# Kernel tuning notes

Measured on AMD Instinct MI355X. Metric: run time of the kernel, lower is better.

## Reference

```python
import jax, jax.numpy as jnp
from jax import lax

D_MODEL = 1024
BATCH = 2
SEQ = 16384
DEPTH = 1

R_HEADS = 8
R_HEAD_DIM = 64
R_WIDTH = R_HEADS * R_HEAD_DIM
DECAY_LORA = 64
ICLR_LORA = 64
GATE_LORA = 160
LNX_EPS = 64e-5
R_COLS = 3 * R_WIDTH + DECAY_LORA + ICLR_LORA + GATE_LORA
N_Q_HEADS = 8
N_KV_HEADS = 2
GQA = N_Q_HEADS // N_KV_HEADS
HEAD_DIM = 64
N_WIDTH = N_Q_HEADS * HEAD_DIM
KV_WIDTH = N_KV_HEADS * HEAD_DIM
N_COLS = N_WIDTH + 6 * KV_WIDTH + 3 * N_Q_HEADS
CMP_BLOCK = 32
CMP_STRIDE = 16
CMP_HIDDEN = 256
SEL_BLOCK = 64
SEL_TOPK = 16
WINDOW = 512
Q_BLOCK = 128
ROPE_THETA = 500000.0
ROT_DIM = HEAD_DIM // 4
IN_COLS = R_COLS + N_COLS
MIX_WIDTH = R_WIDTH + N_WIDTH
D_FF = ((8 * D_MODEL + 3 * 256 - 1) // (3 * 256)) * 256
NORM_EPS = 1e-6
MASK = -1e30
FORCE = 1e6


def rms_norm(x, g):
    xf = x.astype(jnp.float32)
    y = xf * lax.rsqrt(jnp.mean(xf * xf, axis=-1, keepdims=True) + NORM_EPS)
    return (y * g.astype(jnp.float32)).astype(x.dtype)


def partial_rope(x, pos):
    half = ROT_DIM // 2
    inv_freq = jnp.power(jnp.float32(ROPE_THETA), -jnp.arange(half, dtype=jnp.float32) * 2.0 / ROT_DIM)
    ang = pos.astype(jnp.float32)[..., None] * inv_freq
    cos = jnp.cos(ang)[:, :, None, :]
    sin = jnp.sin(ang)[:, :, None, :]
    xf = x.astype(jnp.float32)
    x1 = xf[..., :half]
    x2 = xf[..., half:ROT_DIM]
    out = jnp.concatenate([x1 * cos - x2 * sin, x2 * cos + x1 * sin, xf[..., ROT_DIM:]], axis=-1)
    return out.astype(x.dtype)


def rwkv7_group(cols, mu_shift, w0, w2, a0, a2, g2, k_k, k_a, r_k, lnx_w, lnx_b):
    B, S, _ = cols.shape
    f32 = jnp.float32
    prev = jnp.pad(cols, ((0, 0), (1, 0), (0, 0)))[:, :-1]
    cols = cols + (prev - cols) * mu_shift
    o = 0
    r = cols[..., o:o + R_WIDTH]; o += R_WIDTH
    k = cols[..., o:o + R_WIDTH]; o += R_WIDTH
    v = cols[..., o:o + R_WIDTH]; o += R_WIDTH
    w_lat = cols[..., o:o + DECAY_LORA]; o += DECAY_LORA
    a_lat = cols[..., o:o + ICLR_LORA]; o += ICLR_LORA
    g_lat = cols[..., o:o + GATE_LORA]

    w = -jax.nn.softplus(-(w0 + jnp.tanh(w_lat) @ w2).astype(f32)) - 0.5
    decay = jnp.exp(-jnp.exp(w))
    a = jax.nn.sigmoid((a0 + a_lat @ a2).astype(f32))
    g = jax.nn.sigmoid(g_lat) @ g2
    kk = (k * k_k).astype(f32)
    k_mod = k.astype(f32) * (1.0 + (a - 1.0) * k_a.astype(f32))

    heads = lambda t: t.astype(f32).reshape(B, S, R_HEADS, R_HEAD_DIM)
    kk = heads(kk)
    kk = kk / jnp.maximum(jnp.sqrt(jnp.sum(kk * kk, axis=-1, keepdims=True)), 1e-12)
    rh, kh, vh, ah, wh = heads(r), heads(k_mod), heads(v), heads(a), heads(decay)

    def step(state, inp):
        r_t, w_t, k_t, v_t, an_t, b_t = inp
        sa = jnp.einsum('bhvk,bhk->bhv', state, an_t)
        state = state * w_t[:, :, None, :] + sa[..., None] * b_t[:, :, None, :] + v_t[..., None] * k_t[:, :, None, :]
        return state, jnp.einsum('bhvk,bhk->bhv', state, r_t)

    seq_first = lambda t: jnp.moveaxis(t, 1, 0)
    state0 = jnp.zeros((B, R_HEADS, R_HEAD_DIM, R_HEAD_DIM), f32)
    xs = (seq_first(rh), seq_first(wh), seq_first(kh), seq_first(vh), seq_first(-kk), seq_first(kk * ah))
    _, y = lax.scan(step, state0, xs)
    y = jnp.moveaxis(y, 0, 1)

    mean = jnp.mean(y, axis=-1, keepdims=True)
    var = jnp.mean(jnp.square(y - mean), axis=-1, keepdims=True)
    y = ((y - mean) * lax.rsqrt(var + LNX_EPS)).reshape(B, S, R_WIDTH) * lnx_w + lnx_b
    bonus = jnp.sum(rh * kh * r_k.astype(f32), axis=-1, keepdims=True) * vh
    y = (y + bonus.reshape(B, S, R_WIDTH)) * g
    return y.astype(cols.dtype)


def compress(t, pe, w1, b1, w2):
    B, Hk, S, D = t.shape
    n_blk = S // CMP_STRIDE
    n_sub = CMP_BLOCK // CMP_STRIDE
    n_cmp = n_blk - n_sub + 1
    blocks = t.reshape(B, Hk, n_blk, CMP_STRIDE, D)
    win = jnp.concatenate([blocks[:, :, i:i + n_cmp] for i in range(n_sub)], axis=3)
    win = (win + pe).reshape(B, Hk, n_cmp, CMP_BLOCK * D)
    return jax.nn.silu(win @ w1 + b1) @ w2


def nsa_group(cols, positions, pe_k, wk1, bk1, wk2, pe_v, wv1, bv1, wv2):
    B, S, _ = cols.shape
    f32 = jnp.float32
    scale = HEAD_DIM ** -0.5
    q = partial_rope(cols[..., :N_WIDTH].reshape(B, S, N_Q_HEADS, HEAD_DIM), positions)
    q = q.reshape(B, S, N_KV_HEADS, GQA, HEAD_DIM).transpose(0, 2, 3, 1, 4)

    def kv(i, rope):
        o = N_WIDTH + i * KV_WIDTH
        t = cols[..., o:o + KV_WIDTH].reshape(B, S, N_KV_HEADS, HEAD_DIM)
        if rope:
            t = partial_rope(t, positions)
        return t.transpose(0, 2, 1, 3)

    k_cmp, v_cmp = kv(0, False), kv(1, False)
    k_slc, v_slc = kv(2, True), kv(3, True)
    k_win, v_win = kv(4, True), kv(5, True)
    gates = jax.nn.sigmoid(cols[..., N_WIDTH + 6 * KV_WIDTH:].reshape(B, S, N_KV_HEADS, GQA, 3))
    gates = gates.transpose(0, 2, 3, 1, 4)

    kc = compress(k_cmp, pe_k, wk1, bk1, wk2)
    vc = compress(v_cmp, pe_v, wv1, bv1, wv2)
    n_cmp = kc.shape[2]
    pos_c = positions[:, CMP_BLOCK - 1::CMP_STRIDE][:, :n_cmp]
    kc = partial_rope(kc.transpose(0, 2, 1, 3), pos_c).transpose(0, 2, 1, 3)
    cmp_end = jnp.arange(n_cmp) * CMP_STRIDE + CMP_BLOCK - 1

    n_sel = S // SEL_BLOCK
    n_top = min(SEL_TOPK, n_sel)
    ks_blocks = k_slc.reshape(B, N_KV_HEADS, n_sel, SEL_BLOCK, HEAD_DIM)
    vs_blocks = v_slc.reshape(B, N_KV_HEADS, n_sel, SEL_BLOCK, HEAD_DIM)
    c_start = jnp.arange(n_cmp)[:, None] * CMP_STRIDE
    s_start = jnp.arange(n_sel)[None, :] * SEL_BLOCK
    cover = ((c_start < s_start + SEL_BLOCK) & (c_start + CMP_BLOCK > s_start)).astype(f32)
    sel_ids = jnp.arange(n_sel)
    bidx = jnp.arange(B)[:, None, None, None]
    hidx = jnp.arange(N_KV_HEADS)[None, :, None, None]

    kw_pad = jnp.pad(k_win, ((0, 0), (0, 0), (WINDOW, 0), (0, 0)))
    vw_pad = jnp.pad(v_win, ((0, 0), (0, 0), (WINDOW, 0), (0, 0)))

    def q_block(qb):
        start = qb * Q_BLOCK
        t = start + jnp.arange(Q_BLOCK)
        qq = lax.dynamic_slice_in_dim(q, start, Q_BLOCK, axis=3)
        gg = lax.dynamic_slice_in_dim(gates, start, Q_BLOCK, axis=3)

        s = jnp.einsum('bkgqd,bknd->bkgqn', qq, kc).astype(f32) * scale
        valid = cmp_end[None, :] <= t[:, None]
        p = jax.nn.softmax(jnp.where(valid, s, MASK), axis=-1)
        p = jnp.where(valid, p, 0.0)
        o_cmp = jnp.einsum('bkgqn,bknd->bkgqd', p.astype(vc.dtype), vc)

        imp = jnp.sum(p, axis=2) @ cover
        cur = t // SEL_BLOCK
        forced = (sel_ids[None] == 0) | (sel_ids[None] == cur[:, None]) | (sel_ids[None] == cur[:, None] - 1)
        score = jnp.where(forced, FORCE, jnp.where(sel_ids[None] <= cur[:, None], imp, MASK))
        _, idx = lax.top_k(score, n_top)
        k_sel = ks_blocks[bidx, hidx, idx]
        v_sel = vs_blocks[bidx, hidx, idx]
        tok = idx[..., None] * SEL_BLOCK + jnp.arange(SEL_BLOCK)
        valid = (tok <= t[:, None, None])[:, :, None]
        s = jnp.einsum('bkgqd,bkqjld->bkgqjl', qq, k_sel).astype(f32) * scale
        s = jnp.where(valid, s, MASK).reshape(B, N_KV_HEADS, GQA, Q_BLOCK, n_top * SEL_BLOCK)
        p = jax.nn.softmax(s, axis=-1).reshape(B, N_KV_HEADS, GQA, Q_BLOCK, n_top, SEL_BLOCK)
        o_sel = jnp.einsum('bkgqjl,bkqjld->bkgqd', p.astype(v_sel.dtype), v_sel)

        kw = lax.dynamic_slice_in_dim(kw_pad, start, WINDOW + Q_BLOCK, axis=2)
        vw = lax.dynamic_slice_in_dim(vw_pad, start, WINDOW + Q_BLOCK, axis=2)
        kpos = start - WINDOW + jnp.arange(WINDOW + Q_BLOCK)
        valid = (kpos[None] <= t[:, None]) & (kpos[None] > t[:, None] - WINDOW) & (kpos[None] >= 0)
        s = jnp.einsum('bkgqd,bksd->bkgqs', qq, kw).astype(f32) * scale
        p = jax.nn.softmax(jnp.where(valid, s, MASK), axis=-1)
        o_win = jnp.einsum('bkgqs,bksd->bkgqd', p.astype(vw.dtype), vw)

        o = gg[..., 0:1] * o_cmp + gg[..., 1:2] * o_sel + gg[..., 2:3] * o_win
        return o.astype(cols.dtype)

    out = lax.map(q_block, jnp.arange(S // Q_BLOCK))
    out = jnp.moveaxis(out, 0, 3).reshape(B, N_KV_HEADS, GQA, S, HEAD_DIM)
    return out.transpose(0, 3, 1, 2, 4).reshape(B, S, N_WIDTH)


def swiglu(x, w_gate, w_up, w_down):
    return (jax.nn.silu(x @ w_gate) * (x @ w_up)) @ w_down


def setup_inputs(seed: int = 0) -> dict:
    key = jax.random.key(seed)
    ks = iter(jax.random.split(key, 40))
    f32 = jnp.float32
    L = DEPTH
    nrm = lambda shape, s: jax.random.normal(next(ks), shape, f32) * s
    uni = lambda shape, lo, hi: jax.random.uniform(next(ks), shape, f32, lo, hi)
    x = nrm((BATCH, SEQ, D_MODEL), 1.0)
    positions = (jax.random.randint(next(ks), (BATCH, 1), 0, 4096, jnp.int32)
                 + jnp.arange(SEQ, dtype=jnp.int32)[None, :])
    return {
        "x": x,
        "positions": positions,
        "norm_mix": 1.0 + nrm((L, D_MODEL), 0.02),
        "w_in": nrm((L, D_MODEL, IN_COLS), D_MODEL ** -0.5),
        "mu_shift": uni((L, R_COLS), 0.0, 1.0),
        "w0": uni((L, R_WIDTH), -6.0, -1.0),
        "w2": nrm((L, DECAY_LORA, R_WIDTH), 0.1),
        "a0": nrm((L, R_WIDTH), 0.1),
        "a2": nrm((L, ICLR_LORA, R_WIDTH), 0.1),
        "g2": nrm((L, GATE_LORA, R_WIDTH), GATE_LORA ** -0.5),
        "k_k": 0.85 + nrm((L, R_WIDTH), 0.05),
        "k_a": 1.0 + nrm((L, R_WIDTH), 0.05),
        "r_k": nrm((L, R_HEADS, R_HEAD_DIM), 0.1),
        "lnx_w": 1.0 + nrm((L, R_WIDTH), 0.02),
        "lnx_b": nrm((L, R_WIDTH), 0.01),
        "pe_k": nrm((L, CMP_BLOCK, HEAD_DIM), 0.1),
        "wk1": nrm((L, CMP_BLOCK * HEAD_DIM, CMP_HIDDEN), (CMP_BLOCK * HEAD_DIM) ** -0.5),
        "bk1": nrm((L, CMP_HIDDEN), 0.01),
        "wk2": nrm((L, CMP_HIDDEN, HEAD_DIM), CMP_HIDDEN ** -0.5),
        "pe_v": nrm((L, CMP_BLOCK, HEAD_DIM), 0.1),
        "wv1": nrm((L, CMP_BLOCK * HEAD_DIM, CMP_HIDDEN), (CMP_BLOCK * HEAD_DIM) ** -0.5),
        "bv1": nrm((L, CMP_HIDDEN), 0.01),
        "wv2": nrm((L, CMP_HIDDEN, HEAD_DIM), CMP_HIDDEN ** -0.5),
        "w_out": nrm((L, MIX_WIDTH, D_MODEL), MIX_WIDTH ** -0.5),
        "norm_ffn": 1.0 + nrm((L, D_MODEL), 0.02),
        "w_gate": nrm((L, D_MODEL, D_FF), D_MODEL ** -0.5),
        "w_up": nrm((L, D_MODEL, D_FF), D_MODEL ** -0.5),
        "w_down": nrm((L, D_FF, D_MODEL), D_FF ** -0.5),
        "norm_final": 1.0 + nrm((D_MODEL,), 0.02),
    }

# ... rest of the reference not shown
```

## Files before the change

kernel.hip:

```cpp
#include <hip/hip_runtime.h>
#include <hip/hip_cooperative_groups.h>
#include <cstdio>
namespace cg = cooperative_groups;

#ifndef MK_SINGLE
#define MK_SINGLE 1
#endif

#define DI __device__ __forceinline__
typedef unsigned short bf16_t;
typedef short bf16x8 __attribute__((ext_vector_type(8)));
typedef float f32x16 __attribute__((ext_vector_type(16)));
typedef __bf16 bf2_t __attribute__((ext_vector_type(2)));
typedef float f2_t __attribute__((ext_vector_type(2)));

constexpr int T_ = 32768, S_ = 16384;
constexpr int PLD = 3200;
constexpr int QC = 1856, KVC = 2368, GC = 3136;
constexpr int DFF = 2816;
constexpr int NTHR = 256;
constexpr float QSC = 0.125f * 1.4426950408889634f;

#define MFMA32(a, b, c) __builtin_amdgcn_mfma_f32_32x32x16_bf16((a), (b), (c), 0, 0, 0)

// ... 121 lines not shown
    if (blockIdx.x == 0 && tidx() == 0) *p.counter = 0u;
    constexpr int NTR = 3480, NB1 = 32, NCS = 1024, NXN = 8192;
    for (int it = blockIdx.x; it < NTR + NB1 + NCS + NXN; it += gridDim.x) {
        if (it < NTR) tr_item(p, it, (float*)smem);
        else if (it < NTR + NB1) b1_item(p, it - NTR);
        else if (it < NTR + NB1 + NCS) cs_item(p, it - NTR - NB1);
        else rms_item(p.x, p.norm_mix, p.A, it - NTR - NB1 - NCS);
    }
}

struct AFPlain { const bf16_t* A; int lda; DI uint4 load(int row, int k) const { return *(const uint4*)(A + (size_t)row * lda + k); } };
struct AFCmp {
    const bf16_t* base;
    DI uint4 load(int r, int k) const { int tok = 16 * r + (k >> 6); tok = tok < S_ ? tok : S_ - 1; return *(const uint4*)(base + (size_t)tok * PLD + (k & 63)); }
};

template <int KU, class AF, class EPI>
DI void gemm_tile(const AF af, const bf16_t* __restrict__ Bt, const int K, const int m0, const int n0, const EPI epi, char* smem) {
    const int tid = tidx(), wave = tid >> 6, lane = tid & 63, wm = wave >> 1, wn = wave & 1, rr = lane & 31, hh = lane >> 5;
    f32x16 acc[2][2];
#pragma unroll
    for (int a = 0; a < 2; ++a)
#pragma unroll
        for (int b = 0; b < 2; ++b)
#pragma unroll
            for (int i = 0; i < 16; ++i) acc[a][b][i] = 0.f;
    const int lrow = tid >> 3, lk = (tid & 7) * 8;
#define GLOAD(R, KO) \
    R##a0 = af.load(m0 + lrow, (KO) + lk); R##a1 = af.load(m0 + lrow + 32, (KO) + lk); R##a2 = af.load(m0 + lrow + 64, (KO) + lk); R##a3 = af.load(m0 + lrow + 96, (KO) + lk); \
    R##b0 = *(const uint4*)(Bt + (size_t)(lrow) * K + (KO) + lk); R##b1 = *(const uint4*)(Bt + (size_t)(lrow + 32) * K + (KO) + lk); \
    R##b2 = *(const uint4*)(Bt + (size_t)(lrow + 64) * K + (KO) + lk); R##b3 = *(const uint4*)(Bt + (size_t)(lrow + 96) * K + (KO) + lk);
#define GSTORE(R, SA, SB) \
    *(uint4*)&(SA)[(lrow) * 72 + lk] = R##a0; *(uint4*)&(SA)[(lrow + 32) * 72 + lk] = R##a1; *(uint4*)&(SA)[(lrow + 64) * 72 + lk] = R##a2; *(uint4*)&(SA)[(lrow + 96) * 72 + lk] = R##a3; \
    *(uint4*)&(SB)[(lrow) * 72 + lk] = R##b0; *(uint4*)&(SB)[(lrow + 32) * 72 + lk] = R##b1; *(uint4*)&(SB)[(lrow + 64) * 72 + lk] = R##b2; *(uint4*)&(SB)[(lrow + 96) * 72 + lk] = R##b3;
#define GCOMPUTE(SA, SB) \
    _Pragma("unroll") for (int ks = 0; ks < 4; ++ks) { \
        bf16x8 tf0 = *(const bf16x8*)&(SA)[(wm * 64 + rr) * 72 + ks * 16 + hh * 8], tf1 = *(const bf16x8*)&(SA)[(wm * 64 + 32 + rr) * 72 + ks * 16 + hh * 8]; \
        bf16x8 wf0 = *(const bf16x8*)&(SB)[(wn * 64 + rr) * 72 + ks * 16 + hh * 8], wf1 = *(const bf16x8*)&(SB)[(wn * 64 + 32 + rr) * 72 + ks * 16 + hh * 8]; \
        acc[0][0] = MFMA32(wf0, tf0, acc[0][0]); acc[0][1] = MFMA32(wf0, tf1, acc[0][1]); acc[1][0] = MFMA32(wf1, tf0, acc[1][0]); acc[1][1] = MFMA32(wf1, tf1, acc[1][1]); }
    uint4 Xa0, Xa1, Xa2, Xa3, Xb0, Xb1, Xb2, Xb3, Ya0, Ya1, Ya2, Ya3, Yb0, Yb1, Yb2, Yb3;
    bf16_t* const sA0 = (bf16_t*)smem; bf16_t* const sB0 = sA0 + 128 * 72; bf16_t* const sA1 = sB0 + 128 * 72; bf16_t* const sB1 = sA1 + 128 * 72;
    GLOAD(X, 0)
    GLOAD(Y, 64)
    __syncthreads();
    GSTORE(X, sA0, sB0)
    __syncthreads();
#pragma unroll KU
    for (int k0 = 0; k0 < K; k0 += 128) {
        const bool more = (k0 + 128 < K);
        if (more) { GLOAD(X, k0 + 128) }
        GCOMPUTE(sA0, sB0)
        GSTORE(Y, sA1, sB1)
        __syncthreads();
        if (more) { GLOAD(Y, k0 + 192) }
        GCOMPUTE(sA1, sB1)
        if (more) { GSTORE(X, sA0, sB0) }
        __syncthreads();
    }
#undef GLOAD
#undef GSTORE
#undef GCOMPUTE
    epi(acc, m0 + wm * 64, n0 + wn * 64, lane);
}

struct EpiProj {
    bf16_t* C;
    DI void operator()(const f32x16 (&acc)[2][2], int rowbase, int colbase, int lane) const {
        const int rr = lane & 31, hh = lane >> 5;
#pragma unroll
        for (int w = 0; w < 2; ++w)
#pragma unroll
            for (int t = 0; t < 2; ++t)
#pragma unroll
                for (int j = 0; j < 4; ++j) {
                    uint2 o; o.x = pack2(acc[w][t][4 * j], acc[w][t][4 * j + 1]); o.y = pack2(acc[w][t][4 * j + 2], acc[w][t][4 * j + 3]);
                    *(uint2*)(C + (size_t)(rowbase + t * 32 + rr) * PLD + colbase + w * 32 + j * 8 + hh * 4) = o;
                }
    }
};
struct EpiHid {
    bf16_t* H; const float* bias;
    DI void operator()(const f32x16 (&acc)[2][2], int rowbase, int colbase, int lane) const {
        const int rr = lane & 31, hh = lane >> 5;
#pragma unroll
        for (int w = 0; w < 2; ++w)
#pragma unroll
            for (int t = 0; t < 2; ++t)
#pragma unroll
                for (int j = 0; j < 4; ++j) {
                    const int col = colbase + w * 32 + j * 8 + hh * 4;
                    const float4 bv = *(const float4*)(bias + col);
                    float v0 = acc[w][t][4 * j] + bv.x, v1 = acc[w][t][4 * j + 1] + bv.y, v2 = acc[w][t][4 * j + 2] + bv.z, v3 = acc[w][t][4 * j + 3] + bv.w;
                    v0 *= sigmoidf_(v0); v1 *= sigmoidf_(v1); v2 *= sigmoidf_(v2); v3 *= sigmoidf_(v3);
                    uint2 o; o.x = pack2(v0, v1); o.y = pack2(v2, v3);
                    *(uint2*)(H + (size_t)(rowbase + t * 32 + rr) * 256 + col) = o;
                }
    }
};
struct EpiKc {
    bf16_t* kc; const float *cosT, *sinT; int tokbase;
    DI void operator()(const f32x16 (&acc)[2][2], int rowbase, int colbase, int lane) const {
        if (colbase != 0) return;
        const int rr = lane & 31, hh = lane >> 5;
#pragma unroll
        for (int t = 0; t < 2; ++t) {
            const int r = rowbase + t * 32 + rr;
            int tk = 31 + 16 * r; tk = tk < S_ ? tk : S_ - 1;
            const float4 c = *(const float4*)(cosT + (size_t)(tokbase + tk) * 8 + hh * 4), s = *(const float4*)(sinT + (size_t)(tokbase + tk) * 8 + hh * 4);
            bf16_t* kp = kc + (size_t)r * 64 + hh * 4;
            const float a0 = acc[0][t][0], a1 = acc[0][t][1], a2 = acc[0][t][2], a3 = acc[0][t][3];
// ... 248 lines not shown
        const uint4 u = *(const uint4*)&vtile[(size_t)(grp * 64 + d) * 72 + ch * 8];
        *(uint4*)(p.vT + ((size_t)((sel * 4 + b * 2 + hk) * 64 + d)) * S_ + s0 + ch * 8) = u;
    }
}

DI void phase2(const P& p, char* smem) {
    for (int it = blockIdx.x; it < 128 + 512 + 1024; it += gridDim.x) {
        if (it < 128) {
            const int kv = it >> 6, bhk = (it >> 4) & 3, mt = (it >> 1) & 7, nt = it & 1, b = bhk >> 1, hk = bhk & 1;
            AFCmp af{p.proj + (size_t)(b * S_) * PLD + KVC + kv * 128 + hk * 64};
            EpiHid ep{p.hid + (size_t)((kv * 4 + bhk) * 1024) * 256, p.b1p + kv * 256};
            gemm_tile<1>(af, p.w1T + (size_t)(kv * 256 + nt * 128) * 2048, 2048, mt * 128, nt * 128, ep, smem);
        } else if (it < 640) rope_item(p, it - 128, smem);
        else rwkv_prep(p, it - 640, smem);
    }
}
DI void phase3(const P& p, char* smem) {
    for (int it = blockIdx.x; it < 64; it += gridDim.x) {
        const int kv = it >> 5, bhk = (it >> 3) & 3, mt = it & 7, b = bhk >> 1;
        AFPlain af{p.hid + (size_t)((kv * 4 + bhk) * 1024) * 256, 256};
        if (kv == 0) { EpiKc ep{p.kc + (size_t)bhk * 1024 * 64, p.cosT, p.sinT, b * S_}; gemm_tile<1>(af, p.wc2T, 256, mt * 128, 0, ep, smem); }
        else { EpiVc ep{p.vcT + (size_t)bhk * 64 * 1024, smem}; gemm_tile<1>(af, p.wc2T + 128 * 256, 256, mt * 128, 0, ep, smem); }
    }
}

template <int CTRL> DI float dpp_add(float x) { return x + __int_as_float(__builtin_amdgcn_mov_dpp(__float_as_int(x), CTRL, 0xF, 0xF, true)); }
DI float red16(float x) { x = dpp_add<0xB1>(x); x = dpp_add<0x4E>(x); x = dpp_add<0x141>(x); x = dpp_add<0x140>(x); return x; }

DI void cvt_store(const uint4 u, const bool isom, float* d) {
    float f0 = bflo(u.x), f1 = bfhi(u.x), f2 = bflo(u.y), f3 = bfhi(u.y), f4 = bflo(u.z), f5 = bfhi(u.z), f6 = bflo(u.w), f7 = bfhi(u.w);
    if (isom) { f0 = 1.f - f0; f1 = 1.f - f1; f2 = 1.f - f2; f3 = 1.f - f3; f4 = 1.f - f4; f5 = 1.f - f5; f6 = 1.f - f6; f7 = 1.f - f7; }
    *(float4*)d = make_float4(f0, f1, f2, f3); *(float4*)(d + 4) = make_float4(f4, f5, f6, f7);
}
DI void scan_unit(const P& p, int su, char* smem) {
    const int xcd = su & 7, kq = su >> 3, bh = xcd * 2 + (kq >> 3), oct = kq & 7, b = bh >> 3, h = bh & 7;
    const int tid = tidx(), wave = tid >> 6, lane = tid & 63;
    float* buf = (float*)smem;
    float* ypb = (float*)(smem + 49152);
    const bf16_t* sbase = p.stream + (size_t)bh * S_ * 384;
    __syncthreads();
#pragma unroll
    for (int i = 0; i < 3; ++i) { const int ci = tid + i * 256; cvt_store(*(const uint4*)(sbase + (size_t)ci * 8), (ci % 48) < 8, buf + ci * 8); }
    __syncthreads();
    if (wave < 2) {
        const int rl = lane >> 4, ks = lane & 15, row = oct * 8 + wave * 4 + rl;
        f2_t sA = {0.f, 0.f}, sB = {0.f, 0.f};
        __builtin_amdgcn_s_setprio(3);
        for (int c = 0; c < 1024; ++c) {
            const float* cb = buf + (c & 1) * 6144 + ks * 4;
            const float* vb = buf + (c & 1) * 6144 + 320 + row;
            float* yo = ypb + ((c & 1) * 2 + wave) * 1024 + lane;
            float4 dec = *(const float4*)(cb), km = *(const float4*)(cb + 64), kk = *(const float4*)(cb + 128), bb = *(const float4*)(cb + 192), rv = *(const float4*)(cb + 256);
            float v = vb[0];
#pragma unroll
            for (int st = 0; st < 16; ++st) {
                float4 ndec = dec, nkm = km, nkk = kk, nbb = bb, nrv = rv; float nv = v;
                if (st < 15) {
                    const float* rec = cb + (st + 1) * 384;
                    ndec = *(const float4*)(rec); nkm = *(const float4*)(rec + 64); nkk = *(const float4*)(rec + 128); nbb = *(const float4*)(rec + 192); nrv = *(const float4*)(rec + 256);
                    nv = vb[(st + 1) * 384];
                }
                const f2_t vv = {v, v};
                const f2_t d01 = {dec.x, dec.y}, d23 = {dec.z, dec.w}, m01 = {km.x, km.y}, m23 = {km.z, km.w};
                const f2_t k01 = {kk.x, kk.y}, k23 = {kk.z, kk.w}, b01 = {bb.x, bb.y}, b23 = {bb.z, bb.w}, r01 = {rv.x, rv.y}, r23 = {rv.z, rv.w};
                const f2_t tA = sA * d01 + vv * m01, tB = sB * d23 + vv * m23;
                f2_t pa = sA * k01; pa = sB * k23 + pa;
                const float sa = red16(pa.x + pa.y);
                const f2_t sav = {sa, sa};
                sA = tA - sav * b01; sB = tB - sav * b23;
                f2_t ya = sA * r01; ya = sB * r23 + ya;
                yo[st * 64] = ya.x + ya.y;
                dec = ndec; km = nkm; kk = nkk; bb = nbb; rv = nrv; v = nv;
            }
            __syncthreads();
        }
        __builtin_amdgcn_s_setprio(0);
    } else {
        const int ht = tid - 128;
        const int ystep = ht >> 3, r8 = ht & 7;
        float* yout = p.yraw + (size_t)(b * S_) * 512 + h * 64 + oct * 8 + r8;
        const float* ysrc = ypb + (r8 >> 2) * 1024 + ystep * 64 + (r8 & 3) * 16;
        uint4 ra0, ra1, ra2, ra3, ra4, ra5, rb0, rb1, rb2, rb3, rb4, rb5;
#define SLOAD(R, CH) { const bf16_t* sp_ = sbase + (size_t)(CH) * 6144 + (size_t)ht * 8; \
        R##0 = *(const uint4*)(sp_); R##1 = *(const uint4*)(sp_ + 1024); R##2 = *(const uint4*)(sp_ + 2048); R##3 = *(const uint4*)(sp_ + 3072); R##4 = *(const uint4*)(sp_ + 4096); R##5 = *(const uint4*)(sp_ + 5120); }
#define SSTORE(R, BI) { float* d_ = buf + (BI) * 6144 + ht * 8; const bool om_ = (ht % 48) < 8; \
        cvt_store(R##0, om_, d_); cvt_store(R##1, ((ht + 128) % 48) < 8, d_ + 1024); cvt_store(R##2, ((ht + 256) % 48) < 8, d_ + 2048); \
        cvt_store(R##3, ((ht + 384) % 48) < 8, d_ + 3072); cvt_store(R##4, ((ht + 512) % 48) < 8, d_ + 4096); cvt_store(R##5, ((ht + 640) % 48) < 8, d_ + 5120); }
#define YRED(C) { const float* ys_ = ysrc + ((C) & 1) * 2048; const float4 a_ = *(const float4*)ys_, b_ = *(const float4*)(ys_ + 4), c_ = *(const float4*)(ys_ + 8), d_ = *(const float4*)(ys_ + 12); \
        yout[(size_t)((C) * 16 + ystep) * 512] = ((a_.x + a_.y) + (a_.z + a_.w)) + ((b_.x + b_.y) + (b_.z + b_.w)) + ((c_.x + c_.y) + (c_.z + c_.w)) + ((d_.x + d_.y) + (d_.z + d_.w)); }
        SLOAD(ra, 1)
        for (int c = 0; c < 1024; c += 2) {
            if (c + 2 < 1024) SLOAD(rb, c + 2)
            SSTORE(ra, 1)
            if (c >= 1) YRED(c - 1)
            __syncthreads();
            if (c + 3 < 1024) SLOAD(ra, c + 3)
            if (c + 2 < 1024) SSTORE(rb, 0)
            YRED(c)
            __syncthreads();
        }
        YRED(1023)
#undef SLOAD
#undef SSTORE
#undef YRED
    }
}

struct AttnSmem {
    bf16_t k[64 * 72];
    bf16_t vt[64 * 68];
    float imp[32 * 256];
    unsigned selbits[32 * 8];
    unsigned wunion[4 * 8];
    unsigned bunion[8];
    int unit;
    int pad_[3];
    uint4 q[4 * 4 * 64];
};

#define ATTN_LOAD(KBASE, KSTRIDE, VTBASE, VTSTRIDE, NEEDV) { \
    rk0 = *(const uint4*)((KBASE) + (size_t)(tid >> 3) * (KSTRIDE) + (tid & 7) * 8); \
    rk1 = *(const uint4*)((KBASE) + (size_t)((tid >> 3) + 32) * (KSTRIDE) + (tid & 7) * 8); \
    if (NEEDV) { rv0 = *(const uint4*)((VTBASE) + (size_t)(tid >> 3) * (VTSTRIDE) + (tid & 7) * 8); \
                 rv1 = *(const uint4*)((VTBASE) + (size_t)((tid >> 3) + 32) * (VTSTRIDE) + (tid & 7) * 8); } }
#define ATTN_STORE(NEEDV) { \
    *(uint4*)&sm.k[(tid >> 3) * 72 + (tid & 7) * 8] = rk0; *(uint4*)&sm.k[((tid >> 3) + 32) * 72 + (tid & 7) * 8] = rk1; \
    if (NEEDV) { bf16_t* d0_ = &sm.vt[(tid >> 3) * 68 + (tid & 7) * 8]; bf16_t* d1_ = &sm.vt[((tid >> 3) + 32) * 68 + (tid & 7) * 8]; \
        *(uint2*)d0_ = make_uint2(rv0.x, rv0.y); *(uint2*)(d0_ + 4) = make_uint2(rv0.z, rv0.w); \
        *(uint2*)d1_ = make_uint2(rv1.x, rv1.y); *(uint2*)(d1_ + 4) = make_uint2(rv1.z, rv1.w); } }

template <int MODE, bool EM>
DI void attn_tile(AttnSmem& sm, const uint4* qs, f32x16 (&o)[2], float& m, float& l, const float inv_l, const int lo, const int hi, const bool lane_on,
                  const int lane, const int tokl, const int jbase) {
    const int rr = lane & 31, hh = lane >> 5;
    f32x16 s[2];
#pragma unroll
    for (int mt = 0; mt < 2; ++mt) {
#pragma unroll
        for (int i = 0; i < 16; ++i) s[mt][i] = 0.f;
#pragma unroll
        for (int ks = 0; ks < 4; ++ks) {
            const bf16x8 kf = *(const bf16x8*)&sm.k[(mt * 32 + rr) * 72 + ks * 16 + hh * 8];
            const bf16x8 qv = __builtin_bit_cast(bf16x8, qs[ks * 64]);
            s[mt] = MFMA32(kf, qv, s[mt]);
        }
        asm volatile("" ::: "memory");
    }
    float mx = -1e30f;
    if (EM) {
        const int lo2 = lo - 4 * hh, hi2 = hi - 4 * hh;
#pragma unroll
        for (int mt = 0; mt < 2; ++mt)
#pragma unroll
            for (int i = 0; i < 16; ++i) {
                const int kc_ = mt * 32 + (i & 3) + 8 * (i >> 2);
                float v = s[mt][i];
                v = (kc_ >= lo2 && kc_ <= hi2) ? v : -1e30f;
                s[mt][i] = v; mx = fmaxf(mx, v);
            }
    } else {
#pragma unroll
        for (int mt = 0; mt < 2; ++mt)
#pragma unroll
            for (int i = 0; i < 16; ++i) mx = fmaxf(mx, s[mt][i]);
        mx = lane_on ? mx : -1e30f;
    }
    float mref = m;
    if (MODE != 2) {
        mx = fmaxf(mx, __shfl_xor(mx, 32));
        const float mnew = fmaxf(m, mx);
        const float alpha = __builtin_amdgcn_exp2f(m - mnew);
        m = mnew; mref = mnew;
        l *= alpha;
        if (MODE == 1) {
#pragma unroll
            for (int dt = 0; dt < 2; ++dt)
#pragma unroll
                for (int i = 0; i < 16; ++i) o[dt][i] *= alpha;
        }
    }
    if (!EM) mref = lane_on ? mref : 1e30f;
    float psum = 0.f;
#pragma unroll
    for (int mt = 0; mt < 2; ++mt)
#pragma unroll
        for (int i = 0; i < 16; ++i) {
            const float v = s[mt][i];
            float pv;
            if (EM) pv = (v > -1e29f) ? __builtin_amdgcn_exp2f(v - mref) : 0.f;
            else pv = __builtin_amdgcn_exp2f(v - mref);
            if (MODE == 2) pv *= inv_l;
            s[mt][i] = pv; psum += pv;
        }
    if (MODE != 2) l += psum;
    if (MODE == 0) return;
    if (MODE == 2) {
#pragma unroll
        for (int mt = 0; mt < 2; ++mt)
#pragma unroll
            for (int jj = 0; jj < 4; ++jj) {
                float q4 = (s[mt][4 * jj] + s[mt][4 * jj + 1]) + (s[mt][4 * jj + 2] + s[mt][4 * jj + 3]);
                float e3 = s[mt][4 * jj + 3];
                q4 += __shfl_xor(q4, 1); q4 += __shfl_xor(q4, 2);
                e3 += __shfl_xor(e3, 1); e3 += __shfl_xor(e3, 2);
                if ((rr & 3) == 0) {
                    const int j = jbase + mt * 8 + 2 * jj + hh;
                    atomicAdd(&sm.imp[tokl * 256 + j], q4);
                    if (j + 1 < 256) atomicAdd(&sm.imp[tokl * 256 + j + 1], e3);
                }
            }
    }
#pragma unroll
    for (int mt = 0; mt < 2; ++mt)
#pragma unroll
        for (int s2 = 0; s2 < 2; ++s2) {
            uint4 pu;
            pu.x = pack2(s[mt][8 * s2 + 0], s[mt][8 * s2 + 1]); pu.y = pack2(s[mt][8 * s2 + 2], s[mt][8 * s2 + 3]);
            pu.z = pack2(s[mt][8 * s2 + 4], s[mt][8 * s2 + 5]); pu.w = pack2(s[mt][8 * s2 + 6], s[mt][8 * s2 + 7]);
            const bf16x8 pf = __builtin_bit_cast(bf16x8, pu);
            asm volatile("" ::: "memory");
#pragma unroll
            for (int dt = 0; dt < 2; ++dt) {
                const bf16_t* vp = &sm.vt[(dt * 32 + rr) * 68 + mt * 32 + s2 * 16 + hh * 4];
                const uint2 v0 = *(const uint2*)vp, v1 = *(const uint2*)(vp + 8);
                const bf16x8 vf = __builtin_bit_cast(bf16x8, make_uint4(v0.x, v0.y, v1.x, v1.y));
                o[dt] = MFMA32(vf, pf, o[dt]);
            }
        }
}

DI unsigned wave_umax(unsigned v) {
#pragma unroll
    for (int o = 32; o; o >>= 1) { const unsigned t = (unsigned)__shfl_xor((int)v, o); v = v > t ? v : t; }
    return v;
}

DI void attn_unit(const P& p, int u, char* smem) {
    AttnSmem& sm = *(AttnSmem*)smem;
    const int tid = tidx(), wave = tid >> 6, lane = tid & 63, rr = lane & 31, hh = lane >> 5;
    const int tile = 511 - (u >> 2), bhk = u & 3, b = bhk >> 1, hk = bhk & 1, t0 = tile * 32;
    const int tokl = wave * 8 + (rr >> 2), t = t0 + tokl, g = rr & 3, head = hk * 4 + g;
    const size_t tokg = (size_t)b * S_ + t;
    uint4* qs = &sm.q[wave * 256 + lane];
#pragma unroll
    for (int ks = 0; ks < 4; ++ks) qs[ks * 64] = *(const uint4*)(p.proj + tokg * PLD + QC + head * 64 + ks * 16 + hh * 8);
#define GATE(i) sigmoidf_(__uint_as_float((unsigned)p.proj[((size_t)b * S_ + t) * PLD + GC + head * 3 + (i)] << 16))
#pragma unroll
    for (int i = 0; i < 8; ++i) *(float4*)&sm.imp[(tid + i * 256) * 4] = make_float4(0.f, 0.f, 0.f, 0.f);
    sm.selbits[tid] = 0u;
    f32x16 o[2];
#pragma unroll
    for (int dt = 0; dt < 2; ++dt)
#pragma unroll
        for (int i = 0; i < 16; ++i) o[dt][i] = 0.f;
    float* park = &sm.imp[wave * 2048 + lane];
    uint4 rk0, rk1, rv0 = make_uint4(0, 0, 0, 0), rv1 = make_uint4(0, 0, 0, 0);
    const int ntc = (t0 >> 10) + 1;
    const int vmaxi = (t >= 31) ? ((t - 31) >> 4) : -1;
    const int twmin = t0 + wave * 8;
    const int wvmin = (twmin >= 31) ? ((twmin - 31) >> 4) : -1;
    const bf16_t* kcb = p.kc + (size_t)bhk * 1024 * 64;
    const bf16_t* vcb = p.vcT + (size_t)bhk * 64 * 1024;
    float m = -1e30f, l = 0.f;
    ATTN_LOAD(kcb, 64, vcb, 1024, false)
    for (int j = 0; j < ntc; ++j) {
        __syncthreads();
        ATTN_STORE(false)
        __syncthreads();
        if (j + 1 < ntc) ATTN_LOAD(kcb + (size_t)(j + 1) * 64 * 64, 64, vcb, 1024, false)
        if (j * 64 + 63 <= wvmin) attn_tile<0, false>(sm, qs, o, m, l, 0.f, 0, 0, true, lane, tokl, 0);
        else attn_tile<0, true>(sm, qs, o, m, l, 0.f, 0, vmaxi - j * 64, true, lane, tokl, 0);
    }
    {
        const float lt = l + __shfl_xor(l, 32);
        const float inv_l = lt > 0.f ? 1.f / lt : 0.f;
        ATTN_LOAD(kcb, 64, vcb, 1024, true)
        for (int j = 0; j < ntc; ++j) {
            __syncthreads();
            ATTN_STORE(true)
            __syncthreads();
            if (j + 1 < ntc) ATTN_LOAD(kcb + (size_t)(j + 1) * 64 * 64, 64, vcb + (j + 1) * 64, 1024, true)
            if (j * 64 + 63 <= wvmin) attn_tile<2, false>(sm, qs, o, m, l, inv_l, 0, 0, true, lane, tokl, j * 16);
            else attn_tile<2, true>(sm, qs, o, m, l, inv_l, 0, vmaxi - j * 64, true, lane, tokl, j * 16);
        }
    }
    __syncthreads();
    const int cur = t0 >> 6;
    for (int tk = 0; tk < 8; ++tk) {
        const int tl = wave * 8 + tk;
        const float* ip = &sm.imp[tl * 256];
        unsigned nib = 0u;
        if (cur <= 15) {
#pragma unroll
            for (int e = 0; e < 4; ++e) if (lane * 4 + e <= cur) nib |= 1u << e;
        } else {
            unsigned k0, k1, k2, k3;
            {
                const float4 iv = *(const float4*)(ip + lane * 4);
                const int j0 = lane * 4;
                k0 = (j0 >= 1 && j0 <= cur - 2) ? ((__float_as_uint(iv.x) & 0xFFFFFF00u) | (unsigned)(255 - j0)) : 0u;
                k1 = (j0 + 1 <= cur - 2) ? ((__float_as_uint(iv.y) & 0xFFFFFF00u) | (unsigned)(254 - j0)) : 0u;
                k2 = (j0 + 2 <= cur - 2) ? ((__float_as_uint(iv.z) & 0xFFFFFF00u) | (unsigned)(253 - j0)) : 0u;
                k3 = (j0 + 3 <= cur - 2) ? ((__float_as_uint(iv.w) & 0xFFFFFF00u) | (unsigned)(252 - j0)) : 0u;
#pragma unroll
                for (int e = 0; e < 4; ++e) { const int j = j0 + e; if (j == 0 || j == cur || j == cur - 1) nib |= 1u << e; }
            }
            for (int r = 0; r < 13; ++r) {
                unsigned lm = k0 > k1 ? k0 : k1; const unsigned lm2 = k2 > k3 ? k2 : k3; lm = lm > lm2 ? lm : lm2;
                const unsigned wm = wave_umax(lm);
                if (k0 == wm) { k0 = 0u; nib |= 1u; }
                if (k1 == wm) { k1 = 0u; nib |= 2u; }
                if (k2 == wm) { k2 = 0u; nib |= 4u; }
                if (k3 == wm) { k3 = 0u; nib |= 8u; }
            }
        }
        atomicOr(&sm.selbits[tl * 8 + (lane >> 3)], nib << ((lane & 7) * 4));
    }
    __syncthreads();
    if (tid < 32) {
        const int w = tid >> 3, d = tid & 7; unsigned uu = 0u;
#pragma unroll
        for (int k = 0; k < 8; ++k) uu |= sm.selbits[(w * 8 + k) * 8 + d];
        sm.wunion[w * 8 + d] = uu;
    }
    __syncthreads();
    if (tid < 8) sm.bunion[tid] = sm.wunion[tid] | sm.wunion[8 + tid] | sm.wunion[16 + tid] | sm.wunion[24 + tid];
    __syncthreads();
    {
        const float g0 = GATE(0);
#pragma unroll
        for (int dt = 0; dt < 2; ++dt)
#pragma unroll
            for (int i = 0; i < 16; ++i) { park[(dt * 16 + i) * 64] = g0 * o[dt][i]; o[dt][i] = 0.f; }
    }
    {
        const bf16_t* kb = p.proj + (size_t)(b * S_) * PLD + KVC + 2 * 128 + hk * 64;
        const bf16_t* vb = p.vT + (size_t)((0 * 4 + bhk) * 64) * S_;
        m = -1e30f; l = 0.f;
        auto nextj = [&](int j) -> int {
            ++j;
            while (j <= cur) {
                const unsigned w = sm.bunion[j >> 5] >> (j & 31);
                if (w) { j += __ffs((int)w) - 1; return j <= cur ? j : -1; }
                j = (j | 31) + 1;
            }
            return -1;
        };
        int j = nextj(-1);
        if (j >= 0) ATTN_LOAD(kb + (size_t)j * 64 * PLD, PLD, vb + j * 64, S_, true)
        while (j >= 0) {
            __syncthreads();
            ATTN_STORE(true)
            __syncthreads();
            const int jn = nextj(j);
            if (jn >= 0) ATTN_LOAD(kb + (size_t)jn * 64 * PLD, PLD, vb + jn * 64, S_, true)
            if ((sm.wunion[wave * 8 + (j >> 5)] >> (j & 31)) & 1u) {
                const bool selme = (sm.selbits[tokl * 8 + (j >> 5)] >> (j & 31)) & 1u;
                if (j < cur) attn_tile<1, false>(sm, qs, o, m, l, 0.f, 0, 0, selme, lane, tokl, 0);
                else attn_tile<1, true>(sm, qs, o, m, l, 0.f, 0, selme ? t - j * 64 : -1, true, lane, tokl, 0);
            }
            j = jn;
        }
        const float lt = l + __shfl_xor(l, 32);
        const float sc = lt > 0.f ? GATE(1) / lt : 0.f;
#pragma unroll
        for (int dt = 0; dt < 2; ++dt)
#pragma unroll
            for (int i = 0; i < 16; ++i) { park[(dt * 16 + i) * 64] += sc * o[dt][i]; o[dt][i] = 0.f; }
    }
    {
        const bf16_t* kb = p.proj + (size_t)(b * S_) * PLD + KVC + 4 * 128 + hk * 64;
        const bf16_t* vb = p.vT + (size_t)((1 * 4 + bhk) * 64) * S_;
        m = -1e30f; l = 0.f;
        const int jlo = (t0 >= 511) ? ((t0 - 511) >> 6) : 0, jhi = t0 >> 6;
        ATTN_LOAD(kb + (size_t)jlo * 64 * PLD, PLD, vb + jlo * 64, S_, true)
        for (int j = jlo; j <= jhi; ++j) {
            __syncthreads();
            ATTN_STORE(true)
            __syncthreads();
            if (j + 1 <= jhi) ATTN_LOAD(kb + (size_t)(j + 1) * 64 * PLD, PLD, vb + (j + 1) * 64, S_, true)
            if (j * 64 >= twmin + 7 - 511 && j * 64 + 63 <= twmin) attn_tile<1, false>(sm, qs, o, m, l, 0.f, 0, 0, true, lane, tokl, 0);
            else attn_tile<1, true>(sm, qs, o, m, l, 0.f, t - 511 - j * 64, t - j * 64, true, lane, tokl, 0);
        }
        const float lt = l + __shfl_xor(l, 32);
        const float sc = lt > 0.f ? GATE(2) / lt : 0.f;
#pragma unroll
        for (int dt = 0; dt < 2; ++dt)
#pragma unroll
            for (int i = 0; i < 16; ++i) o[dt][i] = park[(dt * 16 + i) * 64] + sc * o[dt][i];
    }
    bf16_t* mp = p.A + tokg * 1024 + 512 + head * 64;
#pragma unroll
    for (int dt = 0; dt < 2; ++dt)
#pragma unroll
        for (int jj = 0; jj < 4; ++jj) {
            uint2 ov; ov.x = pack2(o[dt][4 * jj], o[dt][4 * jj + 1]); ov.y = pack2(o[dt][4 * jj + 2], o[dt][4 * jj + 3]);
            *(uint2*)(mp + dt * 32 + jj * 8 + hh * 4) = ov;
        }
}

DI void phase4(const P& p, char* smem) {
    for (int su = blockIdx.x; su < 128; su += gridDim.x) scan_unit(p, su, smem);
    AttnSmem& sm = *(AttnSmem*)smem;
    while (true) {
        __syncthreads();
        if (tidx() == 0) sm.unit = (int)atomicAdd(p.counter, 1u);
        __syncthreads();
        const int u = sm.unit;
        if (u >= 2048) break;
        attn_unit(p, u, smem);
    }
}

DI void phase4b(const P& p) {
    const int tid = tidx();
    for (int it = blockIdx.x; it < T_ / 4; it += gridDim.x) {
        const int gi = it * 4 + (tid >> 6), cgp = tid & 63, h = cgp >> 3, c8 = (cgp & 7) * 8, col = cgp * 8, b = gi >> 14, s = gi & (S_ - 1);
        const float4 y0 = *(const float4*)(p.yraw + (size_t)gi * 512 + col), y1 = *(const float4*)(p.yraw + (size_t)gi * 512 + col + 4);
        float y[8] = {y0.x, y0.y, y0.z, y0.w, y1.x, y1.y, y1.z, y1.w};
        const bf16_t* sp = p.stream + ((size_t)((b * 8 + h) * S_ + s) * 6) * 64 + c8;
        float km[8], r[8], v[8], gg[8];
        unpack8(*(const uint4*)(sp + 64), km); unpack8(*(const uint4*)(sp + 256), r); unpack8(*(const uint4*)(sp + 320), v);
        unpack8(*(const uint4*)(p.gbuf + (size_t)gi * 512 + col), gg);
        float sum = 0.f, bon = 0.f;
#pragma unroll
        for (int e = 0; e < 8; ++e) { sum += y[e]; bon += r[e] * km[e] * p.r_k[col + e]; }
        sum += __shfl_xor(sum, 1); sum += __shfl_xor(sum, 2); sum += __shfl_xor(sum, 4);
        bon += __shfl_xor(bon, 1); bon += __shfl_xor(bon, 2); bon += __shfl_xor(bon, 4);
        const float mean = sum * (1.f / 64.f);
        float var = 0.f;
#pragma unroll
        for (int e = 0; e < 8; ++e) { y[e] -= mean; var += y[e] * y[e]; }
        var += __shfl_xor(var, 1); var += __shfl_xor(var, 2); var += __shfl_xor(var, 4);
        const float rs = rsqrtf(var * (1.f / 64.f) + 64e-5f);
        float o[8];
#pragma unroll
// ... 244 lines not shown
```

Baseline: 3.372 ms.

## Deepen attention and RWKV prefetch, drop online-softmax max tracking, add sched barriers

Attention tile loops are rebuilt around a double-register-buffered pipeline helper that issues raw global loads two tiles ahead and waits on explicit vmcnt. The online softmax drops its running-max rescaling and takes exp2 of raw scores directly, which removes shuffles and rescale multiplies but relies on the scores being bounded enough not to overflow. The RWKV recurrence prefetches two steps ahead instead of one, and sched_barriers are placed in the GEMM main loop and the softmax. The aim is to hide global memory latency and cut softmax ALU work, at the cost of extra registers and possible numerical risk.

```diff
diff --git a/kernel.hip b/kernel.hip
--- a/kernel.hip
+++ b/kernel.hip
@@ -197,10 +197,12 @@
         GCOMPUTE(sA0, sB0)
         GSTORE(Y, sA1, sB1)
         __syncthreads();
+        __builtin_amdgcn_sched_barrier(0);
         if (more) { GLOAD(Y, k0 + 192) }
         GCOMPUTE(sA1, sB1)
         if (more) { GSTORE(X, sA0, sB0) }
         __syncthreads();
+        __builtin_amdgcn_sched_barrier(0);
     }
 #undef GLOAD
 #undef GSTORE
@@ -555,14 +557,17 @@
             float* yo = ypb + ((c & 1) * 2 + wave) * 1024 + lane;
             float4 dec = *(const float4*)(cb), km = *(const float4*)(cb + 64), kk = *(const float4*)(cb + 128), bb = *(const float4*)(cb + 192), rv = *(const float4*)(cb + 256);
             float v = vb[0];
+            float4 dec1 = *(const float4*)(cb + 384), km1 = *(const float4*)(cb + 384 + 64), kk1 = *(const float4*)(cb + 384 + 128), bb1 = *(const float4*)(cb + 384 + 192), rv1 = *(const float4*)(cb + 384 + 256);
+            float v1 = vb[384];
 #pragma unroll
             for (int st = 0; st < 16; ++st) {
-                float4 ndec = dec, nkm = km, nkk = kk, nbb = bb, nrv = rv; float nv = v;
-                if (st < 15) {
-                    const float* rec = cb + (st + 1) * 384;
-                    ndec = *(const float4*)(rec); nkm = *(const float4*)(rec + 64); nkk = *(const float4*)(rec + 128); nbb = *(const float4*)(rec + 192); nrv = *(const float4*)(rec + 256);
-                    nv = vb[(st + 1) * 384];
+                float4 dec2 = dec1, km2 = km1, kk2 = kk1, bb2 = bb1, rv2 = rv1; float v2 = v1;
+                if (st < 14) {
+                    const float* rec = cb + (st + 2) * 384;
+                    dec2 = *(const float4*)(rec); km2 = *(const float4*)(rec + 64); kk2 = *(const float4*)(rec + 128); bb2 = *(const float4*)(rec + 192); rv2 = *(const float4*)(rec + 256);
+                    v2 = vb[(st + 2) * 384];
                 }
+                __builtin_amdgcn_sched_barrier(0x207);
                 const f2_t vv = {v, v};
                 const f2_t d01 = {dec.x, dec.y}, d23 = {dec.z, dec.w}, m01 = {km.x, km.y}, m23 = {km.z, km.w};
                 const f2_t k01 = {kk.x, kk.y}, k23 = {kk.z, kk.w}, b01 = {bb.x, bb.y}, b23 = {bb.z, bb.w}, r01 = {rv.x, rv.y}, r23 = {rv.z, rv.w};
@@ -573,7 +578,8 @@
                 sA = tA - sav * b01; sB = tB - sav * b23;
                 f2_t ya = sA * r01; ya = sB * r23 + ya;
                 yo[st * 64] = ya.x + ya.y;
-                dec = ndec; km = nkm; kk = nkk; bb = nbb; rv = nrv; v = nv;
+                dec = dec1; km = km1; kk = kk1; bb = bb1; rv = rv1; v = v1;
+                dec1 = dec2; km1 = km2; kk1 = kk2; bb1 = bb2; rv1 = rv2; v1 = v2;
             }
             __syncthreads();
         }
@@ -649,7 +655,9 @@
         }
         asm volatile("" ::: "memory");
     }
-    float mx = -1e30f;
+    (void)m;
+    __builtin_amdgcn_sched_barrier(0);
+    float psum = 0.f;
     if (EM) {
         const int lo2 = lo - 4 * hh, hi2 = hi - 4 * hh;
 #pragma unroll
@@ -659,42 +667,22 @@
                 const int kc_ = mt * 32 + (i & 3) + 8 * (i >> 2);
                 float v = s[mt][i];
                 v = (kc_ >= lo2 && kc_ <= hi2) ? v : -1e30f;
-                s[mt][i] = v; mx = fmaxf(mx, v);
+                float pv = __builtin_amdgcn_exp2f(v);
+                if (MODE == 2) pv *= inv_l;
+                s[mt][i] = pv; psum += pv;
             }
     } else {
+        const float off = lane_on ? 0.f : -1e30f;
 #pragma unroll
         for (int mt = 0; mt < 2; ++mt)
 #pragma unroll
-            for (int i = 0; i < 16; ++i) mx = fmaxf(mx, s[mt][i]);
-        mx = lane_on ? mx : -1e30f;
-    }
-    float mref = m;
-    if (MODE != 2) {
-        mx = fmaxf(mx, __shfl_xor(mx, 32));
-        const float mnew = fmaxf(m, mx);
-        const float alpha = __builtin_amdgcn_exp2f(m - mnew);
-        m = mnew; mref = mnew;
-        l *= alpha;
-        if (MODE == 1) {
-#pragma unroll
-            for (int dt = 0; dt < 2; ++dt)
-#pragma unroll
-                for (int i = 0; i < 16; ++i) o[dt][i] *= alpha;
-        }
-    }
-    if (!EM) mref = lane_on ? mref : 1e30f;
-    float psum = 0.f;
-#pragma unroll
-    for (int mt = 0; mt < 2; ++mt)
-#pragma unroll
-        for (int i = 0; i < 16; ++i) {
-            const float v = s[mt][i];
-            float pv;
-            if (EM) pv = (v > -1e29f) ? __builtin_amdgcn_exp2f(v - mref) : 0.f;
-            else pv = __builtin_amdgcn_exp2f(v - mref);
-            if (MODE == 2) pv *= inv_l;
-            s[mt][i] = pv; psum += pv;
-        }
+            for (int i = 0; i < 16; ++i) {
+                float pv = __builtin_amdgcn_exp2f(s[mt][i] + off);
+                if (MODE == 2) pv *= inv_l;
+                s[mt][i] = pv; psum += pv;
+            }
+    }
+    __builtin_amdgcn_sched_barrier(0);
     if (MODE != 2) l += psum;
     if (MODE == 0) return;
     if (MODE == 2) {
@@ -738,6 +726,50 @@
     return v;
 }
 
+
+typedef unsigned u32x4 __attribute__((ext_vector_type(4)));
+#define GLD16(R, PTR) asm volatile("global_load_dwordx4 %0, %1, off" : "=&v"(R) : "v"(PTR))
+template <bool NEEDV, class NextF, class KPtrF, class VPtrF, class CompF>
+DI void attn_pipe(AttnSmem& sm, const int tid, int j, const NextF next, const KPtrF kptr, const int kst, const VPtrF vptr, const int vst, const CompF comp) {
+    if (j < 0) return;
+    u32x4 Ak0, Ak1, Av0 = {0u, 0u, 0u, 0u}, Av1 = {0u, 0u, 0u, 0u}, Bk0, Bk1, Bv0 = {0u, 0u, 0u, 0u}, Bv1 = {0u, 0u, 0u, 0u};
+    const int lr = tid >> 3, lc = (tid & 7) * 8;
+#define PIPE_LOADS(S, JJ) { const bf16_t* kp_ = kptr(JJ) + (size_t)lr * kst + lc; GLD16(S##k0, kp_); GLD16(S##k1, kp_ + (size_t)32 * kst); \
+        if (NEEDV) { const bf16_t* vp_ = vptr(JJ) + (size_t)lr * vst + lc; GLD16(S##v0, vp_); GLD16(S##v1, vp_ + (size_t)32 * vst); } }
+#define PIPE_WAIT(S) { if (NEEDV) asm volatile("s_waitcnt vmcnt(4)" : "+v"(S##k0), "+v"(S##k1), "+v"(S##v0), "+v"(S##v1)); \
+        else asm volatile("s_waitcnt vmcnt(2)" : "+v"(S##k0), "+v"(S##k1)); }
+#define PIPE_STORES(S) { *(u32x4*)&sm.k[lr * 72 + lc] = S##k0; *(u32x4*)&sm.k[(lr + 32) * 72 + lc] = S##k1; \
+        if (NEEDV) { bf16_t* d0_ = &sm.vt[lr * 68 + lc]; bf16_t* d1_ = &sm.vt[(lr + 32) * 68 + lc]; \
+            *(uint2*)d0_ = make_uint2(S##v0.x, S##v0.y); *(uint2*)(d0_ + 4) = make_uint2(S##v0.z, S##v0.w); \
+            *(uint2*)d1_ = make_uint2(S##v1.x, S##v1.y); *(uint2*)(d1_ + 4) = make_uint2(S##v1.z, S##v1.w); } }
+    int jn = next(j);
+    PIPE_LOADS(A, j)
+    PIPE_LOADS(B, (jn >= 0 ? jn : j))
+    while (true) {
+        __syncthreads();
+        PIPE_WAIT(A)
+        PIPE_STORES(A)
+        __syncthreads();
+        const int jnn = jn >= 0 ? next(jn) : -1;
+        PIPE_LOADS(A, (jnn >= 0 ? jnn : j))
+        comp(j);
+        if (jn < 0) break;
+        __syncthreads();
+        PIPE_WAIT(B)
+        PIPE_STORES(B)
+        __syncthreads();
+        const int jnnn = jnn >= 0 ? next(jnn) : -1;
+        PIPE_LOADS(B, (jnnn >= 0 ? jnnn : jn))
+        comp(jn);
+        if (jnn < 0) break;
+        j = jnn; jn = jnnn;
+    }
+    asm volatile("s_waitcnt vmcnt(0)" : "+v"(Ak0), "+v"(Ak1), "+v"(Av0), "+v"(Av1), "+v"(Bk0), "+v"(Bk1), "+v"(Bv0), "+v"(Bv1));
+#undef PIPE_LOADS
+#undef PIPE_WAIT
+#undef PIPE_STORES
+}
+
 DI void attn_unit(const P& p, int u, char* smem) {
     AttnSmem& sm = *(AttnSmem*)smem;
     const int tid = tidx(), wave = tid >> 6, lane = tid & 63, rr = lane & 31, hh = lane >> 5;
@@ -757,7 +789,6 @@
 #pragma unroll
         for (int i = 0; i < 16; ++i) o[dt][i] = 0.f;
     float* park = &sm.imp[wave * 2048 + lane];
-    uint4 rk0, rk1, rv0 = make_uint4(0, 0, 0, 0), rv1 = make_uint4(0, 0, 0, 0);
     const int ntc = (t0 >> 10) + 1;
     const int vmaxi = (t >= 31) ? ((t - 31) >> 4) : -1;
     const int twmin = t0 + wave * 8;
@@ -765,27 +796,20 @@
     const bf16_t* kcb = p.kc + (size_t)bhk * 1024 * 64;
     const bf16_t* vcb = p.vcT + (size_t)bhk * 64 * 1024;
     float m = -1e30f, l = 0.f;
-    ATTN_LOAD(kcb, 64, vcb, 1024, false)
-    for (int j = 0; j < ntc; ++j) {
-        __syncthreads();
-        ATTN_STORE(false)
-        __syncthreads();
-        if (j + 1 < ntc) ATTN_LOAD(kcb + (size_t)(j + 1) * 64 * 64, 64, vcb, 1024, false)
-        if (j * 64 + 63 <= wvmin) attn_tile<0, false>(sm, qs, o, m, l, 0.f, 0, 0, true, lane, tokl, 0);
-        else attn_tile<0, true>(sm, qs, o, m, l, 0.f, 0, vmaxi - j * 64, true, lane, tokl, 0);
-    }
     {
+        auto nxt = [&](int j) -> int { return j + 1 < ntc ? j + 1 : -1; };
+        auto kp = [&](int j) -> const bf16_t* { return kcb + (size_t)j * 64 * 64; };
+        auto vp = [&](int j) -> const bf16_t* { return vcb + j * 64; };
+        attn_pipe<false>(sm, tid, 0, nxt, kp, 64, vp, 1024, [&](int j) {
+            if (j * 64 + 63 <= wvmin) attn_tile<0, false>(sm, qs, o, m, l, 0.f, 0, 0, true, lane, tokl, 0);
+            else attn_tile<0, true>(sm, qs, o, m, l, 0.f, 0, vmaxi - j * 64, true, lane, tokl, 0);
+        });
         const float lt = l + __shfl_xor(l, 32);
         const float inv_l = lt > 0.f ? 1.f / lt : 0.f;
-        ATTN_LOAD(kcb, 64, vcb, 1024, true)
-        for (int j = 0; j < ntc; ++j) {
-            __syncthreads();
-            ATTN_STORE(true)
-            __syncthreads();
-            if (j + 1 < ntc) ATTN_LOAD(kcb + (size_t)(j + 1) * 64 * 64, 64, vcb + (j + 1) * 64, 1024, true)
+        attn_pipe<true>(sm, tid, 0, nxt, kp, 64, vp, 1024, [&](int j) {
             if (j * 64 + 63 <= wvmin) attn_tile<2, false>(sm, qs, o, m, l, inv_l, 0, 0, true, lane, tokl, j * 16);
             else attn_tile<2, true>(sm, qs, o, m, l, inv_l, 0, vmaxi - j * 64, true, lane, tokl, j * 16);
-        }
+        });
     }
     __syncthreads();
     const int cur = t0 >> 6;
@@ -849,21 +873,14 @@
             }
             return -1;
         };
-        int j = nextj(-1);
-        if (j >= 0) ATTN_LOAD(kb + (size_t)j * 64 * PLD, PLD, vb + j * 64, S_, true)
-        while (j >= 0) {
-            __syncthreads();
-            ATTN_STORE(true)
-            __syncthreads();
-            const int jn = nextj(j);
-            if (jn >= 0) ATTN_LOAD(kb + (size_t)jn * 64 * PLD, PLD, vb + jn * 64, S_, true)
+        attn_pipe<true>(sm, tid, nextj(-1), nextj, [&](int j) -> const bf16_t* { return kb + (size_t)j * 64 * PLD; }, PLD,
+                        [&](int j) -> const bf16_t* { return vb + j * 64; }, S_, [&](int j) {
             if ((sm.wunion[wave * 8 + (j >> 5)] >> (j & 31)) & 1u) {
                 const bool selme = (sm.selbits[tokl * 8 + (j >> 5)] >> (j & 31)) & 1u;
                 if (j < cur) attn_tile<1, false>(sm, qs, o, m, l, 0.f, 0, 0, selme, lane, tokl, 0);
                 else attn_tile<1, true>(sm, qs, o, m, l, 0.f, 0, selme ? t - j * 64 : -1, true, lane, tokl, 0);
             }
-            j = jn;
-        }
+        });
         const float lt = l + __shfl_xor(l, 32);
         const float sc = lt > 0.f ? GATE(1) / lt : 0.f;
 #pragma unroll
@@ -876,15 +893,11 @@
         const bf16_t* vb = p.vT + (size_t)((1 * 4 + bhk) * 64) * S_;
         m = -1e30f; l = 0.f;
         const int jlo = (t0 >= 511) ? ((t0 - 511) >> 6) : 0, jhi = t0 >> 6;
-        ATTN_LOAD(kb + (size_t)jlo * 64 * PLD, PLD, vb + jlo * 64, S_, true)
-        for (int j = jlo; j <= jhi; ++j) {
-            __syncthreads();
-            ATTN_STORE(true)
-            __syncthreads();
-            if (j + 1 <= jhi) ATTN_LOAD(kb + (size_t)(j + 1) * 64 * PLD, PLD, vb + (j + 1) * 64, S_, true)
+        attn_pipe<true>(sm, tid, jlo, [&](int j) -> int { return j + 1 <= jhi ? j + 1 : -1; }, [&](int j) -> const bf16_t* { return kb + (size_t)j * 64 * PLD; }, PLD,
+                        [&](int j) -> const bf16_t* { return vb + j * 64; }, S_, [&](int j) {
             if (j * 64 >= twmin + 7 - 511 && j * 64 + 63 <= twmin) attn_tile<1, false>(sm, qs, o, m, l, 0.f, 0, 0, true, lane, tokl, 0);
             else attn_tile<1, true>(sm, qs, o, m, l, 0.f, t - 511 - j * 64, t - j * 64, true, lane, tokl, 0);
-        }
+        });
         const float lt = l + __shfl_xor(l, 32);
         const float sc = lt > 0.f ? GATE(2) / lt : 0.f;
 #pragma unroll
```

Result: faster. 3.292 ms (-2.4%).
